# Kernel optimization log

Measured on AMD Instinct MI355X. Metric: run time of the kernel, lower is better.

Reference implementation:

```python
import jax, jax.numpy as jnp
from jax import lax
import numpy as np

D_MODEL = 1024
BATCH = 8
SEQ = 4096
DEPTH = 1
DEC_BATCH = 128
DEC_SEQ = 8
PAST_LEN = 16384

SW_HEADS = 8
SW_KV_HEADS = 2
SW_GROUP = SW_HEADS // SW_KV_HEADS
SW_HEAD_DIM = 64
WINDOW = 128
SW_BLOCK = 128
HG_HEADS = 4
HG_KEY_DIM = 128
HG_VAL_DIM = 128
HG_CHUNK = 64
MEM_LEN = 256
MX_HEADS = 4
MX_HEAD_DIM = 128

SW_Q = SW_HEADS * SW_HEAD_DIM
SW_KV = SW_KV_HEADS * SW_HEAD_DIM
HG_K = HG_HEADS * HG_KEY_DIM
HG_V = HG_HEADS * HG_VAL_DIM
MX_W = MX_HEADS * MX_HEAD_DIM
N_BRANCH = 3
IN_SIZES = (SW_Q, SW_KV, SW_KV, HG_K, HG_K, HG_V, HG_V, MX_W, N_BRANCH * D_MODEL)
IN_WIDTH = sum(IN_SIZES)
IN_OFFSETS = tuple(int(o) for o in np.cumsum(IN_SIZES)[:-1])
D_FF = ((8 * D_MODEL + 3 * 256 - 1) // (3 * 256)) * 256
ALPHA = (2.0 * DEPTH) ** 0.25
BETA = (8.0 * DEPTH) ** -0.25
LN_EPS = 1e-5
RMS_EPS = 1e-6


def layer_norm(x, w, b):
    xf = x.astype(jnp.float32)
    mu = jnp.mean(xf, axis=-1, keepdims=True)
    var = jnp.mean(jnp.square(xf - mu), axis=-1, keepdims=True)
    return ((xf - mu) * lax.rsqrt(var + LN_EPS) * w.astype(jnp.float32) + b.astype(jnp.float32)).astype(x.dtype)


def alibi_slopes(n):
    return 2.0 ** (-8.0 * jnp.arange(1, n + 1, dtype=jnp.float32) / n)


def sink_attention(q, k, v, dist, valid, sinks):
    s = jnp.einsum('bnqkgd,bnskd->bnkgqs', q, k, preferred_element_type=jnp.float32) * (SW_HEAD_DIM ** -0.5)
    slopes = alibi_slopes(SW_HEADS).reshape(SW_KV_HEADS, SW_GROUP)[:, :, None, None]
    s = s - slopes * dist[:, None, None].astype(jnp.float32)
    s = jnp.where(valid[:, None, None], s, -jnp.inf)
    sink = sinks.astype(jnp.float32).reshape(SW_KV_HEADS, SW_GROUP)[:, :, None, None]
    m = jnp.maximum(jnp.max(s, axis=-1, keepdims=True), sink)
    p = jnp.exp(s - m)
    denom = jnp.sum(p, axis=-1, keepdims=True) + jnp.exp(sink - m)
    return jnp.einsum('bnkgqs,bnskd->bnqkgd', (p / denom).astype(v.dtype), v)


def window_attention_prompt(q, k, v, sinks):
    B, T = q.shape[:2]
    nb = T // SW_BLOCK
    qb = q.reshape(B, nb, SW_BLOCK, SW_KV_HEADS, SW_GROUP, SW_HEAD_DIM)

    def with_prev(a):
        a = a.reshape(B, nb, SW_BLOCK, SW_KV_HEADS, SW_HEAD_DIM)
        prev = jnp.concatenate([jnp.zeros_like(a[:, :1]), a[:, :-1]], axis=1)
        return jnp.concatenate([prev, a], axis=2)

    kk, vv = with_prev(k), with_prev(v)
    blk = jnp.arange(nb)[:, None] * SW_BLOCK
    qpos = blk + jnp.arange(SW_BLOCK)[None]
    kpos = blk - SW_BLOCK + jnp.arange(2 * SW_BLOCK)[None]
    dist = qpos[:, :, None] - kpos[:, None, :]
    valid = (dist >= 0) & (dist < WINDOW) & (kpos[:, None, :] >= 0)
    o = sink_attention(qb, kk, vv, dist, valid, sinks)
    return o.reshape(B, T, SW_Q)


def window_attention_sample(q, k, v, k_buf, v_buf, sinks):
    B, T = q.shape[:2]
    W = k_buf.shape[1]
    kk = jnp.concatenate([k_buf, k], axis=1)
    vv = jnp.concatenate([v_buf, v], axis=1)
    qpos = PAST_LEN + jnp.arange(T)
    kpos = jnp.concatenate([PAST_LEN - W + jnp.arange(W), PAST_LEN + jnp.arange(T)])
    dist = (qpos[:, None] - kpos[None, :])[None]
    valid = (dist >= 0) & (dist < WINDOW)
    o = sink_attention(q.reshape(B, 1, T, SW_KV_HEADS, SW_GROUP, SW_HEAD_DIM),
                       kk[:, None], vv[:, None], dist, valid, sinks)
    return o.reshape(B, T, SW_Q), kk[:, -W:], vv[:, -W:]


def hgrn2_chunkwise(q, k, v, logf, s0):
    B, T = q.shape[:2]
    C = min(HG_CHUNK, T)
    nc = -(-T // C)
    pad = nc * C - T

    def blocks(a):
        a = jnp.pad(a, ((0, 0), (0, pad), (0, 0), (0, 0)))
        return a.reshape(B, nc, C, a.shape[2], a.shape[3]).transpose(1, 0, 3, 2, 4)

    causal = jnp.tril(jnp.ones((C, C), dtype=bool))[:, :, None]

    def step(S, inp):
        qc, kc, vc, gc = inp
        b = jnp.cumsum(gc, axis=2)
        o_inter = jnp.einsum('bhtd,bhde->bhte', qc * jnp.exp(b), S)
        diff = b[:, :, :, None, :] - b[:, :, None, :, :]
        decay = jnp.exp(jnp.where(causal, diff, -jnp.inf))
        A = jnp.einsum('bhtd,bhsd,bhtsd->bhts', qc, kc, decay)
        o = o_inter + jnp.einsum('bhts,bhse->bhte', A, vc)
        b_last = b[:, :, -1:, :]
        S_new = jnp.exp(b_last[:, :, 0, :])[..., None] * S + jnp.einsum('bhsd,bhse->bhde', kc * jnp.exp(b_last - b), vc)
        return S_new, o

    S_fin, o = lax.scan(step, s0, (blocks(q), blocks(k), blocks(v), blocks(logf)))
    o = o.transpose(1, 0, 3, 2, 4).reshape(B, nc * C, q.shape[2], v.shape[3])[:, :T]
    return o, S_fin


def memory_attention(q, mem_k, mem_v):
    B, T = q.shape[:2]
    s = jnp.einsum('bthd,bshd->bhts', q, mem_k, preferred_element_type=jnp.float32) * (MX_HEAD_DIM ** -0.5)
    p = jax.nn.softmax(s, axis=-1)
    return jnp.einsum('bhts,bshd->bthd', p.astype(mem_v.dtype), mem_v).reshape(B, T, MX_W)


def decoder_layer(x, k_buf, v_buf, hg_s0, mem_k, mem_v, lw):
    B, T, _ = x.shape
    f32 = jnp.float32
    proj = x @ lw['w_in']
    sq, sk, sv, hq, hf, hi, hg, mq, gl = jnp.split(proj, IN_OFFSETS, axis=-1)
    sq = sq.reshape(B, T, SW_HEADS, SW_HEAD_DIM)
    sk = sk.reshape(B, T, SW_KV_HEADS, SW_HEAD_DIM)
    sv = sv.reshape(B, T, SW_KV_HEADS, SW_HEAD_DIM)
    if k_buf is None:
        o_sw = window_attention_prompt(sq, sk, sv, lw['sinks'])
        new_k, new_v = sk[:, T - WINDOW:], sv[:, T - WINDOW:]
    else:
        o_sw, new_k, new_v = window_attention_sample(sq, sk, sv, k_buf, v_buf, lw['sinks'])
    lb = lw['hg_lb']
    f = lb + (1.0 - lb) * jax.nn.sigmoid(hf.astype(f32))
    hshape = (B, T, HG_HEADS, HG_KEY_DIM)
    q_h = jax.nn.silu(hq.astype(f32)).reshape(hshape)
    k_h = (1.0 - f).reshape(hshape)
    logf = jnp.log(f).reshape(hshape)
    v_h = hi.astype(f32).reshape(B, T, HG_HEADS, HG_VAL_DIM)
    s0 = jnp.zeros((B, HG_HEADS, HG_KEY_DIM, HG_VAL_DIM), f32) if hg_s0 is None else hg_s0.astype(f32)
    o_h, s_fin = hgrn2_chunkwise(q_h, k_h, v_h, logf, s0)
    o_h = o_h * lax.rsqrt(jnp.mean(jnp.square(o_h), axis=-1, keepdims=True) + RMS_EPS) * lw['hg_norm_w'].astype(f32)
    o_h = (o_h.reshape(B, T, HG_V) * jax.nn.silu(hg.astype(f32))).astype(x.dtype)
    o_m = memory_attention(mq.reshape(B, T, MX_HEADS, MX_HEAD_DIM), mem_k, mem_v)
    g = jax.nn.sigmoid(gl.astype(f32)).reshape(B, T, N_BRANCH, D_MODEL).astype(x.dtype)
    mix = (g[:, :, 0] * (o_sw @ lw['w_up_sw'])
           + g[:, :, 1] * (o_h @ lw['w_up_hg'])
           + g[:, :, 2] * (o_m @ lw['w_up_mx']))
    h = layer_norm(ALPHA * x + mix @ lw['w_o'], lw['ln1_w'], lw['ln1_b'])
    ff_gate, ff_up = jnp.split(h @ lw['w_ffn_in'], 2, axis=-1)
    y = layer_norm(ALPHA * h + (jax.nn.silu(ff_gate) * ff_up) @ lw['w_ffn_out'], lw['ln2_w'], lw['ln2_b'])
    return y, new_k, new_v, s_fin


def setup_inputs(seed: int = 0) -> dict:
    key = jax.random.key(seed)
    ks = jax.random.split(key, 26)

    def nrm(k, shape, scale=1.0):
        return jax.random.normal(k, shape, jnp.float32) * scale

    win_buf = min(WINDOW, PAST_LEN)
    return {
        'x_prompt': nrm(ks[0], (BATCH, SEQ, D_MODEL)),
        'x_sample': nrm(ks[1], (DEC_BATCH, DEC_SEQ, D_MODEL)),
        'cache_k_win': nrm(ks[2], (DEPTH, DEC_BATCH, win_buf, SW_KV_HEADS, SW_HEAD_DIM)),
        'cache_v_win': nrm(ks[3], (DEPTH, DEC_BATCH, win_buf, SW_KV_HEADS, SW_HEAD_DIM)),
        'state_hgrn': nrm(ks[4], (DEPTH, DEC_BATCH, HG_HEADS, HG_KEY_DIM, HG_VAL_DIM), 0.5),
        'cache_mem_k': nrm(ks[5], (DEPTH, DEC_BATCH, MEM_LEN, MX_HEADS, MX_HEAD_DIM)),
        'cache_mem_v': nrm(ks[6], (DEPTH, DEC_BATCH, MEM_LEN, MX_HEADS, MX_HEAD_DIM)),
        'mem_prompt': nrm(ks[7], (BATCH, MEM_LEN, D_MODEL)),
        'ln0_w': 1.0 + nrm(ks[8], (D_MODEL,), 0.02),
        'ln0_b': nrm(ks[9], (D_MODEL,), 0.02),
        'w_in': nrm(ks[10], (DEPTH, D_MODEL, IN_WIDTH), D_MODEL ** -0.5),
        'w_up_sw': nrm(ks[11], (DEPTH, SW_Q, D_MODEL), SW_Q ** -0.5),
        'w_up_hg': nrm(ks[12], (DEPTH, HG_V, D_MODEL), HG_V ** -0.5),
        'w_up_mx': nrm(ks[13], (DEPTH, MX_W, D_MODEL), MX_W ** -0.5),
        'sw_sinks': nrm(ks[14], (DEPTH, SW_HEADS), 0.5),
        'hg_lower_bound': nrm(ks[15], (DEPTH + 1, HG_K), 0.1),
        'hg_norm_w': 1.0 + nrm(ks[16], (DEPTH, HG_VAL_DIM), 0.02),
        'w_mem_kv': nrm(ks[17], (DEPTH, D_MODEL, 2 * MX_W), D_MODEL ** -0.5),
        'w_o': nrm(ks[18], (DEPTH, D_MODEL, D_MODEL), BETA * D_MODEL ** -0.5),
        'ln1_w': 1.0 + nrm(ks[19], (DEPTH, D_MODEL), 0.02),
        'ln1_b': nrm(ks[20], (DEPTH, D_MODEL), 0.02),
        'w_ffn_in': nrm(ks[21], (DEPTH, D_MODEL, 2 * D_FF), D_MODEL ** -0.5),
        'w_ffn_out': nrm(ks[22], (DEPTH, D_FF, D_MODEL), BETA * D_FF ** -0.5),
        'ln2_w': 1.0 + nrm(ks[23], (DEPTH, D_MODEL), 0.02),
        'ln2_b': nrm(ks[24], (DEPTH, D_MODEL), 0.02),
    }


def reference(x_prompt, x_sample, cache_k_win, cache_v_win, state_hgrn, cache_mem_k, cache_mem_v, mem_prompt,
              ln0_w, ln0_b, w_in, w_up_sw, w_up_hg, w_up_mx, sw_sinks, hg_lower_bound, hg_norm_w, w_mem_kv,
              w_o, ln1_w, ln1_b, w_ffn_in, w_ffn_out, ln2_w, ln2_b):
    lower = jnp.cumsum(jax.nn.softmax(hg_lower_bound.astype(jnp.float32), axis=0), axis=0)
    xp = layer_norm(x_prompt, ln0_w, ln0_b)
    xs = layer_norm(x_sample, ln0_w, ln0_b)
    bp = mem_prompt.shape[0]
    kp_l, vp_l, sp_l, mkp_l, mvp_l, ks_l, vs_l, ss_l = [], [], [], [], [], [], [], []
    for l in range(DEPTH):
        lw = {'w_in': w_in[l], 'w_up_sw': w_up_sw[l], 'w_up_hg': w_up_hg[l], 'w_up_mx': w_up_mx[l],
              'sinks': sw_sinks[l], 'hg_lb': lower[l], 'hg_norm_w': hg_norm_w[l], 'w_o': w_o[l],
              'ln1_w': ln1_w[l], 'ln1_b': ln1_b[l], 'w_ffn_in': w_ffn_in[l], 'w_ffn_out': w_ffn_out[l],
              'ln2_w': ln2_w[l], 'ln2_b': ln2_b[l]}
        mkv = (mem_prompt @ w_mem_kv[l]).reshape(bp, MEM_LEN, 2, MX_HEADS, MX_HEAD_DIM)
        mk, mv = mkv[:, :, 0], mkv[:, :, 1]
        xp, kp, vp, sp = decoder_layer(xp, None, None, None, mk, mv, lw)
        xs, ks_, vs_, ss = decoder_layer(xs, cache_k_win[l], cache_v_win[l], state_hgrn[l],
                                         cache_mem_k[l], cache_mem_v[l], lw)
        kp_l.append(kp); vp_l.append(vp); sp_l.append(sp); mkp_l.append(mk); mvp_l.append(mv)
# ... rest of the reference not shown
```

## Files before the change

### kernel.hip

```cpp
#include <hip/hip_runtime.h>
#include <hip/hip_cooperative_groups.h>
#include <cstdio>
#include <cstdint>
namespace cg = cooperative_groups;

#define LAS __attribute__((address_space(3)))
typedef unsigned short bf16_t;
typedef short bf16x8 __attribute__((ext_vector_type(8)));
typedef short s16x4 __attribute__((ext_vector_type(4)));
typedef float f32x4 __attribute__((ext_vector_type(4)));
typedef float f32x2 __attribute__((ext_vector_type(2)));
typedef float f32x16 __attribute__((ext_vector_type(16)));
typedef unsigned u32x4 __attribute__((ext_vector_type(4)));
typedef unsigned u32x2 __attribute__((ext_vector_type(2)));
typedef __bf16 bfv2 __attribute__((ext_vector_type(2)));
#define DI __device__ __forceinline__

constexpr int DM = 1024, BATCH = 8, SEQ = 4096, DECB = 128, DECS = 8;
constexpr int MP = BATCH * SEQ, MS = DECB * DECS, MT = MP + MS;
constexpr int NPJ = 6400;
constexpr int C_SQ = 0, C_SK = 512, C_HQ = 768, C_HF = 1280, C_HI = 1792, C_HG = 2304, C_MQ = 2816, C_GL = 3328;
constexpr int C_MIX = 3328, C_Z = 0, C_H = 1024, C_ACT = 2048;
constexpr int DFF = 2816;
constexpr float ALPHA = 1.189207115f;
constexpr float LOG2E = 1.4426950408889634f;
constexpr size_t O_YP = 0, O_YS = 33554432, O_KWP = 34603008, O_VWP = 34734080, O_SP = 34865152, O_MKP = 35389440, O_MVP = 36438016,
                 O_KWS = 37486592, O_VWS = 39583744, O_SS = 41680896;
constexpr size_t S_WTIN = 0, S_WTMKV = 13107200, S_WTUP = 15204352, S_WTO = 18350080, S_WTF1 = 20447232, S_WTF2 = 31981568,
                 S_XN = 37748736, S_MKB = 111149056, S_MVT = 113246208, S_VTSW = 115343360, S_LB = 123731968, S_KSW = 123736064;
constexpr size_t W_PROJ = 0, W_HST = 432537600, W_HD = 466092032, W_BAR = 466354176, W_ZP = 466370560, W_END = 466370560 + 8388608;

DI unsigned pk2(float lo, float hi) { f32x2 v = {lo, hi}; bfv2 b = __builtin_convertvector(v, bfv2); return __builtin_bit_cast(unsigned, b); }
DI bf16_t f2bf(float x) { return (bf16_t)(pk2(x, 0.f) & 0xffffu); }
DI float bf2f(bf16_t b) { return __uint_as_float(((unsigned)b) << 16); }
DI float bflo(unsigned w) { return __uint_as_float(w << 16); }
DI float bfhi(unsigned w) { return __uint_as_float(w & 0xffff0000u); }
DI float fexp2(float x) { return __builtin_amdgcn_exp2f(x); }
DI float fexp(float x) { return __builtin_amdgcn_exp2f(x * LOG2E); }
DI float frcp(float x) { return __builtin_amdgcn_rcpf(x); }
DI float fsigmoid(float x) { return frcp(1.0f + fexp(-x)); }
DI float fsilu(float x) { return x * fsigmoid(x); }
DI float flog(float x) { return __builtin_amdgcn_logf(x) * 0.6931471805599453f; }
DI u32x4 pack8(f32x4 a, f32x4 b) { u32x4 w; w.x = pk2(a[0], a[1]); w.y = pk2(a[2], a[3]); w.z = pk2(b[0], b[1]); w.w = pk2(b[2], b[3]); return w; }
DI bf16x8 ld8f_bf(const float* p) { const f32x4 a = __builtin_nontemporal_load((const f32x4*)p), b = __builtin_nontemporal_load((const f32x4*)(p + 4));     return __builtin_bit_cast(bf16x8, pack8(a, b)); }

namespace pg8 {
constexpr int BM = 256, BK = 64, HALF = 128, HTB = HALF * BK * 2, STAGE_BYTES = 8 * HTB, NXCD = 8, WGM = 8;
__host__ __device__ __forceinline__ int lds_byte(int r, int c) { const int st = (r >> 4) * 2 + (c >> 5), rr = r & 15, cc = c & 31, ob = rr * 64 + cc * 2; return st * 1024 + (ob ^ (((ob >> 9) & 1) << 5)); }
__host__ __device__ __forceinline__ void stage_rc(int b, int& R, int& C) { const int st = b / 1024, sb = b % 1024, swz = sb ^ (((sb >> 9) & 1) << 5); R = (st >> 1) * 16 + swz / 64; C = (st & 1) * 32 + (swz % 64) / 2; }
__host__ __device__ __forceinline__ int perm32(int rho) { const int n = rho >> 4, i = rho & 15; return 8 * (i >> 2) + 4 * n + (i & 3); }
struct Unit { int pm, pn, k; };
DI void swz_tile(int L, int nM, int nN, int& pm, int& pn) {
    const int nwg = nM * nN; int wgid = L; { const int q = nwg / NXCD, r = nwg % NXCD, xcd = wgid % NXCD, off = wgid / NXCD; wgid = (xcd < r ? xcd * (q + 1) : r * (q + 1) + (xcd - r) * q) + off; }
    const int nig = WGM * nN, gid = wgid / nig, fm = gid * WGM, gsz = (nM - fm) < WGM ? (nM - fm) : WGM;
    pm = fm + ((wgid % nig) % gsz); pn = (wgid % nig) / gsz;
}
template <class Epi, class Sched>
DI void gemm_phase(LAS unsigned char* lds, const Sched& S, const Epi& E) {
    const int tid = threadIdx.x, wid = __builtin_amdgcn_readfirstlane(tid >> 6), lane = tid & 63, wr = wid >> 2, wc = wid & 3, fr = lane & 15, fq = lane >> 4;
    const int K = S.K, lda = S.lda, ldb = S.ldb(), nt = K / BK;
    unsigned voffA[2], voffB[2];
#pragma unroll
    for (int i = 0; i < 2; ++i) { int R, C; stage_rc(tid * 16 + i * 8192, R, C); const int Rb = (R & ~31) + perm32(R & 31);
        voffA[i] = (unsigned)(R * lda + C) * 2u; voffB[i] = (unsigned)(Rb * ldb + C) * 2u; }
    const size_t kstep = (size_t)(BK * 2);
    const size_t hstepA = (size_t)HALF * lda * 2, hstepB = (size_t)HALF * ldb * 2;
    const unsigned ldsw = (unsigned)wid * 1024u;
    const int aoff = lds_byte(wr * 64 + fr, fq * 8), boff = lds_byte(wc * 32 + fr, fq * 8);
#define PG8_SA(b, h) (((b) * 2 + (h)) * HTB)
#define PG8_SB(b, h) ((4 + (b) * 2 + (h)) * HTB)
#define PG8_STAGE(bufoff, gbase, voff) do { _Pragma("unroll") for (int _i = 0; _i < 2; ++_i) \
        __builtin_amdgcn_global_load_lds((const unsigned*)((const char*)(gbase) + (voff)[_i]), (LAS unsigned*)(lds + (bufoff) + ldsw + _i * 8192), 16, 0, 0); } while (0)
#define PG8_LDA(dst, b, h) do { _Pragma("unroll") for (int m = 0; m < 4; ++m) _Pragma("unroll") for (int k = 0; k < 2; ++k) dst[m][k] = *(const LAS bf16x8*)(lds + PG8_SA(b, h) + aoff + m * 2048 + k * 1024); } while (0)
#define PG8_LDB(dst, b, h) do { _Pragma("unroll") for (int n = 0; n < 2; ++n) _Pragma("unroll") for (int k = 0; k < 2; ++k) dst[n][k] = *(const LAS bf16x8*)(lds + PG8_SB(b, h) + boff + n * 2048 + k * 1024); } while (0)
#define PG8_MMA(ai, bj, At, Bt) do { __builtin_amdgcn_s_setprio(1); _Pragma("unroll") for (int m = 0; m < 4; ++m) _Pragma("unroll") for (int n = 0; n < 2; ++n) _Pragma("unroll") for (int k = 0; k < 2; ++k) \
        acc[ai][bj][m][n] = __builtin_amdgcn_mfma_f32_16x16x32_bf16(Bt[n][k], At[m][k], acc[ai][bj][m][n], 0, 0, 0); __builtin_amdgcn_s_setprio(0); } while (0)
#define PG8_WAIT_V(n) asm volatile("s_waitcnt vmcnt(" #n ")" ::: "memory")
// ... 149 lines not shown
#pragma unroll
        for (int ai = 0; ai < 2; ++ai)
#pragma unroll
            for (int m = 0; m < 4; ++m) { const int row = u.pm * 256 + ai * 128 + wr * 64 + m * 16 + fr;
                bf16_t* prow = proj + (size_t)row * NPJ + pn * 256 + wc * 32 + fq * 8;
#pragma unroll
                for (int bj = 0; bj < 2; ++bj) { f32x4 v0 = acc[ai][bj][m][0], v1 = acc[ai][bj][m][1];
                    if (pn == 2) {
                        const int kvh = wc >> 1, d = (wc & 1) * 32 + fq * 8;
                        float* o = nullptr;
                        if (row >= MP) { const int bs = (row - MP) >> 3, t = (row - MP) & 7; o = out + (bj ? O_VWS : O_KWS) + ((size_t)(bs * 128 + 120 + t) * 2 + kvh) * 64 + d; }
                        else { const int t = row & 4095; if (t >= 3968) o = out + (bj ? O_VWP : O_KWP) + ((size_t)((row >> 12) * 128 + t - 3968) * 2 + kvh) * 64 + d; }
                        if (o) { *(f32x4*)o = v0; *(f32x4*)(o + 4) = v1; }
                        if (row < MP) { const int tt = row & 4095, bk = ((row >> 12) * 2 + kvh);
                            if (bj == 0) *(u32x4*)(ksw + ((((((size_t)bk * 128 + (tt >> 5)) * 4 + (d >> 4)) * 2 + ((d >> 3) & 1)) * 32 + (tt & 31)) * 8)) = pack8(v0, v1);
                            else { const int w16 = tt & 15; bf16_t* t = vtsw + (((((size_t)bk * 256 + (tt >> 4)) * 2 + ((w16 >> 2) & 1)) * 64 + d) * 8) + (w16 & 3) + 4 * (w16 >> 3);
#pragma unroll
                                for (int j = 0; j < 4; ++j) { t[j * 8] = f2bf(v0[j]); t[(4 + j) * 8] = f2bf(v1[j]); } } }
                        continue;
                    }
                    if (pn < 2) { v0 *= 0.125f * LOG2E; v1 *= 0.125f * LOG2E; }
                    else if (pn < 5 || (pn >= 9 && pn < 11)) {
#pragma unroll
                        for (int j = 0; j < 4; ++j) { v0[j] = fsilu(v0[j]); v1[j] = fsilu(v1[j]); } }
                    else if (pn < 7) { const f32x4 l0 = lbv[bj][0], l1 = lbv[bj][1];
#pragma unroll
                        for (int j = 0; j < 4; ++j) { v0[j] = flog(l0[j] + (1.0f - l0[j]) * fsigmoid(v0[j])); v1[j] = flog(l1[j] + (1.0f - l1[j]) * fsigmoid(v1[j])); } }
                    else if (pn < 9) {}
                    else if (pn < 13) { v0 *= 0.08838834764831845f * LOG2E; v1 *= 0.08838834764831845f * LOG2E; }
                    else {
#pragma unroll
                        for (int j = 0; j < 4; ++j) { v0[j] = fsigmoid(v0[j]); v1[j] = fsigmoid(v1[j]); } }
                    const u32x4 w8 = pack8(v0, v1);
                    if (mode == 0) __builtin_nontemporal_store(w8, (u32x4*)(prow + bj * 128)); else asm volatile("" :: "v"(w8));
                } }
    }
};
struct EpiUp {
    bf16_t* proj; bool dry;
    DI void operator()(Acc& acc, const Unit& u, int wr, int wc, int fr, int fq) const {
        asm volatile("" : "+v"(fr), "+v"(fq));
        bf16_t* base = proj + (size_t)(u.pm * 256 + wr * 64 + fr) * NPJ + C_GL + u.pn * 256 + wc * 32 + fq * 8;
        {
            u32x4 g[2][4][2];
#pragma unroll
            for (int ai = 0; ai < 2; ++ai)
#pragma unroll
                for (int m = 0; m < 4; ++m)
#pragma unroll
                    for (int bj = 0; bj < 2; ++bj) g[ai][m][bj] = *(const u32x4*)(base + (size_t)(ai * 128 + m * 16) * NPJ + u.k * 1024 + bj * 128);
#pragma unroll
            for (int ai = 0; ai < 2; ++ai)
#pragma unroll
                for (int m = 0; m < 4; ++m)
#pragma unroll
                    for (int bj = 0; bj < 2; ++bj) { const u32x4 q = g[ai][m][bj]; f32x4& v0 = acc[ai][bj][m][0]; f32x4& v1 = acc[ai][bj][m][1];
                        v0[0] *= bflo(q.x); v0[1] *= bfhi(q.x); v0[2] *= bflo(q.y); v0[3] *= bfhi(q.y); v1[0] *= bflo(q.z); v1[1] *= bfhi(q.z); v1[2] *= bflo(q.w); v1[3] *= bfhi(q.w); }
        }
        if (u.k > 0) {
            u32x4 g[2][4][2];
#pragma unroll
            for (int ai = 0; ai < 2; ++ai)
#pragma unroll
                for (int m = 0; m < 4; ++m)
#pragma unroll
                    for (int bj = 0; bj < 2; ++bj) g[ai][m][bj] = *(const u32x4*)(base + (size_t)(ai * 128 + m * 16) * NPJ + bj * 128);
#pragma unroll
// ... 203 lines not shown
    DI void post_s(f32x16& s, int tl, int r, int h) const { const float sl = fexp2(-(float)(kvh * 4 + (r >> 3) + 1)) * LOG2E;
#pragma unroll
        for (int i = 0; i < 16; ++i) { const int dist = 128 + (r & 7) - (32 * tl + crow(i, h)); s[i] = (dist >= 0 && dist < 128) ? s[i] - sl * (float)dist : -INFINITY; } }
    DI void ostore(int r, int d, u32x2 w) const { if (!dry) *(u32x2*)(proj + (size_t)(MP + b * 8 + (r & 7)) * NPJ + C_SQ + (kvh * 4 + (r >> 3)) * 64 + d) = w; }
};
struct AttMemP {
    static constexpr int D = 128, NCH = 8; static constexpr bool VSPLIT = false;
    bf16_t* qo; const bf16_t* kb; const bf16_t* vb; bool dry;
    DI AttMemP(bf16_t* proj, const bf16_t* mk, const bf16_t* mvt, int b, int hd, int g, bool dry_) {
        const int lane = threadIdx.x & 63, r = lane & 31, h = lane >> 5, bh = b * 4 + hd;
        qo = proj + (size_t)(b * 4096 + 32 * g + r) * NPJ + C_MQ + hd * 128; kb = mk + (size_t)bh * (8 * 4096) + h * 256 + r * 8; vb = mvt + (size_t)bh * (16 * 2048) + h * 1024 + r * 8; dry = dry_; }
    DI bf16x8 qfrag(int, int d0) const { return *(const bf16x8*)(qo + d0); }
    DI float m_init(int) const { return -INFINITY; }
    DI float l_init() const { return 0.0f; }
    DI int cbeg() const { return 0; }
    DI int tile(int c) const { return c; }
    DI bf16x8 kfrag_t(int tl, int kk) const { return *(const bf16x8*)(kb + (size_t)tl * 4096 + kk * 512); }
    DI bf16x8 vfrag_t(int tl, int s2, int dd) const { return *(const bf16x8*)(vb + (size_t)tl * 4096 + s2 * 2048 + dd * 256); }
    DI void init_s(f32x16& s, int) const { zero16(s); }
    DI void post_s(f32x16&, int, int, int) const {}
    DI void ostore(int, int d, u32x2 w) const { if (!dry) *(u32x2*)(qo + d) = w; }
};
struct AttMemS {
    static constexpr int D = 128, NCH = 8; static constexpr bool VSPLIT = true;
    bf16_t* proj; const float* mk; const float* mv; int b, hd; bool dry;
    DI bf16x8 qfrag(int r, int d0) const { return *(const bf16x8*)(proj + (size_t)(MP + b * 8 + (r & 7)) * NPJ + C_MQ + hd * 128 + d0); }
    DI float m_init(int) const { return -INFINITY; }
    DI float l_init() const { return 0.0f; }
    DI int cbeg() const { return 0; }
    DI int tile(int c) const { return c; }
    DI bf16x8 kfrag_t(int tl, int kk) const { const int lane = threadIdx.x & 63; return ld8f_bf(mk + ((size_t)(b * 256 + 32 * tl + (lane & 31)) * 4 + hd) * 128 + 16 * kk + 8 * (lane >> 5)); }
    DI bf16x8 vfrag_t(int tl, int s2, int dd) const { const int lane = threadIdx.x & 63; const float* p = mv + ((size_t)(b * 256 + 32 * tl + 16 * s2 + 4 * (lane >> 5)) * 4 + hd) * 128 + 32 * dd + (lane & 31); f32x4 a, c;
#pragma unroll
        for (int j = 0; j < 4; ++j) { a[j] = __builtin_nontemporal_load(p + (size_t)j * 512); c[j] = __builtin_nontemporal_load(p + (size_t)(8 + j) * 512); }
        return __builtin_bit_cast(bf16x8, pack8(a, c)); }
    DI void init_s(f32x16& s, int) const { zero16(s); }
    DI void post_s(f32x16&, int, int, int) const {}
    DI void ostore(int r, int d, u32x2 w) const { if (r < 8 && !dry) *(u32x2*)(proj + (size_t)(MP + b * 8 + r) * NPJ + C_MQ + hd * 128 + d) = w; }
};

constexpr int HQ_OFF = 0, HK_OFF = 17408, HKT_OFF = 34816, HVT_OFF = 53248, HA_OFF = 71680, HD_OFF = 80896, HBP_OFF = 81408, HSS_OFF = 83456, HRS_OFF = 85504;
constexpr int HOB_OFF = 85760, OBP = 132;
constexpr int QP = 136, TP = 72;
template <bool OUT> DI void hgrn_item(LAS unsigned char* lds, bf16_t* proj, float* hst, float* hdv, const float* normw, int item, bool dry) {
    const int tid = threadIdx.x, lane = tid & 63, w = __builtin_amdgcn_readfirstlane(tid >> 6);
    const int b = item >> 6, h = (item >> 4) & 3, c = item & 15;
    const int d = tid & 127, tq = tid >> 7;
    LAS bf16_t* Qt = (LAS bf16_t*)(lds + HQ_OFF); LAS bf16_t* Kt = (LAS bf16_t*)(lds + HK_OFF); LAS bf16_t* KtT = (LAS bf16_t*)(lds + HKT_OFF);
    LAS bf16_t* VT = (LAS bf16_t*)(lds + HVT_OFF); LAS bf16_t* Ab = (LAS bf16_t*)(lds + HA_OFF);
    LAS float* Dv = (LAS float*)(lds + HD_OFF); LAS float* bpart = (LAS float*)(lds + HBP_OFF); LAS float* ssq = (LAS float*)(lds + HSS_OFF); LAS float* rsd = (LAS float*)(lds + HRS_OFF);
    const int e16 = lane & 15, rq = lane >> 4;
    f32x4 st[8];
    float* hs = hst + (size_t)item * 16384 + (size_t)(w * 8) * 256 + lane * 4;
    if (OUT) {
#pragma unroll
        for (int i = 0; i < 8; ++i) st[i] = *(const f32x4*)(hs + i * 256);
    } else {
#pragma unroll
        for (int i = 0; i < 8; ++i) st[i] = (f32x4){0.f, 0.f, 0.f, 0.f};
    }
    float btot = 0.f;
    unsigned rg[8], rqv[8], rvv[8];
#define HG_LOAD(SC) do { const size_t r0_ = (size_t)b * 4096 + c * 256 + (SC) * 64 + tq * 16; const bf16_t* pg_ = proj + r0_ * NPJ + h * 128 + d; \
        _Pragma("unroll") for (int i = 0; i < 8; ++i) { const bf16_t* p0_ = pg_ + (size_t)(2 * i) * NPJ; const bf16_t* p1_ = p0_ + NPJ; \
            rg[i] = (unsigned)p0_[C_HF] | ((unsigned)p1_[C_HF] << 16); rvv[i] = (unsigned)p0_[C_HI] | ((unsigned)p1_[C_HI] << 16); \
            if (OUT) rqv[i] = (unsigned)p0_[C_HQ] | ((unsigned)p1_[C_HQ] << 16); } } while (0)
    HG_LOAD(0);
// ... 92 lines not shown
                if (!dry) *(u32x4*)(proj + (row0 + tt) * NPJ + C_HQ + h * 128 + e0) = pack8(y0, y1); }
        }
    }
    if (!OUT) {
#pragma unroll
        for (int i = 0; i < 8; ++i) *(f32x4*)(hs + i * 256) = st[i];
        if (tq == 0) hdv[(size_t)item * 128 + d] = fexp(btot);
    }
}
DI void hgrn_scan(float* hst, const float* hdv, float* out, int gt, bool dry) {
    const int bh = gt >> 12, rem = gt & 4095, w = rem >> 9, tile = (rem >> 6) & 7, lane = rem & 63;
    const int d0 = 16 * tile + 4 * (lane >> 4), e = 16 * w + (lane & 15);
    f32x4 S = {0.f, 0.f, 0.f, 0.f};
#pragma unroll 4
    for (int c = 0; c < 16; ++c) { const int item = bh * 16 + c; float* p = hst + (size_t)item * 16384 + (size_t)(w * 8 + tile) * 256 + lane * 4;
        const f32x4 loc = *(const f32x4*)p; const f32x4 dv = *(const f32x4*)(hdv + (size_t)item * 128 + d0);
        if (!dry) *(f32x4*)p = S; S = dv * S + loc; }
#pragma unroll
    for (int r = 0; r < 4; ++r) out[O_SP + ((size_t)bh * 128 + d0 + r) * 128 + e] = S[r];
}
DI void hgrn_sample_item(LAS unsigned char* lds, bf16_t* proj, const float* state, float* out, const float* normw, int item, bool dry) {
    const int tid = threadIdx.x, lane = tid & 63, w = tid >> 6;
    const int b = item >> 2, h = item & 3, e = tid & 127, dq = tid >> 7;
    LAS float* F = (LAS float*)lds;
    LAS float* Kk = F + 1024;
    LAS float* Q = Kk + 1024;
    LAS float* V = Q + 1024;
    LAS float* OP = V + 1024;
    for (int i = tid; i < 1024; i += 512) { const int t = i >> 7, dd = i & 127; const bf16_t* pr = proj + (size_t)(MP + b * 8 + t) * NPJ + h * 128 + dd;
        const float f = fexp(bf2f(pr[C_HF])); F[i] = f; Kk[i] = 1.0f - f; Q[i] = bf2f(pr[C_HQ]); V[i] = bf2f(pr[C_HI]); }
    float S[32];
    const float* sp = state + ((size_t)(b * 4 + h) * 128 + dq * 32) * 128 + e;
#pragma unroll
    for (int i = 0; i < 32; ++i) S[i] = __builtin_nontemporal_load(sp + (size_t)i * 128);
    __syncthreads();
#pragma unroll 1
    for (int t = 0; t < 8; ++t) { const float v = V[t * 128 + e]; float op = 0.f;
#pragma unroll
        for (int i = 0; i < 32; ++i) { const int dd = dq * 32 + i; S[i] = F[t * 128 + dd] * S[i] + Kk[t * 128 + dd] * v; op += Q[t * 128 + dd] * S[i]; }
        OP[(t * 4 + dq) * 128 + e] = op; }
    float* so = out + O_SS + ((size_t)(b * 4 + h) * 128 + dq * 32) * 128 + e;
#pragma unroll
    for (int i = 0; i < 32; ++i) __builtin_nontemporal_store(S[i], so + (size_t)i * 128);
    __syncthreads();
    {
        const int t = w; float o0 = 0.f, o1 = 0.f;
#pragma unroll
        for (int q = 0; q < 4; ++q) { o0 += OP[(t * 4 + q) * 128 + lane]; o1 += OP[(t * 4 + q) * 128 + 64 + lane]; }
        float ss = o0 * o0 + o1 * o1;
#pragma unroll
        for (int x = 1; x < 64; x <<= 1) ss += __shfl_xor(ss, x);
        const float rs = __builtin_amdgcn_rsqf(ss * (1.0f / 128.0f) + 1e-6f);
        bf16_t* pr = proj + (size_t)(MP + b * 8 + t) * NPJ + h * 128;
        const float g0 = bf2f(pr[C_HG + lane]), g1 = bf2f(pr[C_HG + 64 + lane]);
        __syncthreads();
        if (!dry) { pr[C_HQ + lane] = f2bf(o0 * rs * normw[lane] * g0); pr[C_HQ + 64 + lane] = f2bf(o1 * rs * normw[64 + lane] * g1); }
    }
    __syncthreads();
}

DI float wave_sum(float v) {
#pragma unroll
    for (int o = 1; o < 64; o <<= 1) v += __shfl_xor(v, o);
    return v;
}
DI void transpose_item(const float* W, int K, int N, bf16_t* WT, int k0, int n0, int drow0, LAS float* scr, int lane) {
#pragma unroll 8
    for (int i = 0; i < 32; ++i) { const int kk = 2 * i + (lane >> 5); scr[kk * 33 + (lane & 31)] = __builtin_nontemporal_load(W + (size_t)(k0 + kk) * N + n0 + (lane & 31)); }
    asm volatile("s_waitcnt lgkmcnt(0)" ::: "memory");
    const int c = lane & 7;
#pragma unroll
    for (int j = 0; j < 4; ++j) { const int n = (lane >> 3) + 8 * j; const LAS float* s = scr + (8 * c) * 33 + n;
        u32x4 o; o.x = pk2(s[0 * 33], s[1 * 33]); o.y = pk2(s[2 * 33], s[3 * 33]); o.z = pk2(s[4 * 33], s[5 * 33]); o.w = pk2(s[6 * 33], s[7 * 33]);
        *(u32x4*)(WT + (size_t)(drow0 + n) * K + k0 + 8 * c) = o; }
    asm volatile("s_waitcnt lgkmcnt(0)" ::: "memory");
}
DI void ln_row_f32_to_bf16(const float* x, const float* w, const float* bb, bf16_t* o, int lane) {
    const f32x4* xr = (const f32x4*)x + lane; f32x4 v[4]; float s = 0.f;
#pragma unroll
    for (int j = 0; j < 4; ++j) { v[j] = __builtin_nontemporal_load(xr + 64 * j); s += (v[j][0] + v[j][1]) + (v[j][2] + v[j][3]); }
    const float mean = wave_sum(s) * (1.f / 1024.f); float s2 = 0.f;
#pragma unroll
    for (int j = 0; j < 4; ++j) { v[j] = v[j] - mean; s2 += (v[j][0] * v[j][0] + v[j][1] * v[j][1]) + (v[j][2] * v[j][2] + v[j][3] * v[j][3]); }
    const float rstd = __builtin_amdgcn_rsqf(wave_sum(s2) * (1.f / 1024.f) + 1e-5f);
#pragma unroll
    for (int j = 0; j < 4; ++j) { const f32x4 ww = ((const f32x4*)w)[64 * j + lane], bv = ((const f32x4*)bb)[64 * j + lane]; const f32x4 y = v[j] * rstd * ww + bv;
        u32x2 p; p.x = pk2(y[0], y[1]); p.y = pk2(y[2], y[3]); ((u32x2*)o)[64 * j + lane] = p; }
}
template <bool F32OUT> DI void ln_row_bf16(const bf16_t* z, const float* w, const float* bb, void* o, int lane) {
    float v[16]; float s = 0.f;
#pragma unroll
    for (int j = 0; j < 2; ++j) { const u32x4 p = *(const u32x4*)(z + 512 * j + 8 * lane);
        v[8 * j + 0] = bflo(p.x); v[8 * j + 1] = bfhi(p.x); v[8 * j + 2] = bflo(p.y); v[8 * j + 3] = bfhi(p.y); v[8 * j + 4] = bflo(p.z); v[8 * j + 5] = bfhi(p.z); v[8 * j + 6] = bflo(p.w); v[8 * j + 7] = bfhi(p.w); }
#pragma unroll
    for (int i = 0; i < 16; ++i) s += v[i];
    const float mean = wave_sum(s) * (1.f / 1024.f); float s2 = 0.f;
#pragma unroll
    for (int i = 0; i < 16; ++i) { v[i] -= mean; s2 += v[i] * v[i]; }
    const float rstd = __builtin_amdgcn_rsqf(wave_sum(s2) * (1.f / 1024.f) + 1e-5f);
#pragma unroll
    for (int j = 0; j < 2; ++j) { const int c = 512 * j + 8 * lane; const f32x4 w0 = *(const f32x4*)(w + c), w1 = *(const f32x4*)(w + c + 4), b0 = *(const f32x4*)(bb + c), b1 = *(const f32x4*)(bb + c + 4);
        f32x4 y0, y1;
#pragma unroll
        for (int i = 0; i < 4; ++i) { y0[i] = v[8 * j + i] * rstd * w0[i] + b0[i]; y1[i] = v[8 * j + 4 + i] * rstd * w1[i] + b1[i]; }
        if (F32OUT) { __builtin_nontemporal_store(y0, (f32x4*)((float*)o + c)); __builtin_nontemporal_store(y1, (f32x4*)((float*)o + c + 4)); }
        else *(u32x4*)((bf16_t*)o + c) = pack8(y0, y1); }
}

#define XB_TMO      128
#define XB_XCNT(j)  (256  + 64 * (j))
#define XB_XSUB(j)  (1280 + 64 * (j))
#define XB_XGEN(j)  (2304 + 64 * (j))
#define XB_TOP      3328
#define XB_TOPGEN   3392
#define XCD_BAR_WORDS 3456
#define XB_SPIN_CAP (1u << 18)

__device__ __forceinline__ unsigned xb_ld(unsigned* p)              { return __hip_atomic_load(p, __ATOMIC_RELAXED, __HIP_MEMORY_SCOPE_AGENT); }
__device__ __forceinline__ unsigned xb_add(unsigned* p, unsigned v) { return __hip_atomic_fetch_add(p, v, __ATOMIC_RELAXED, __HIP_MEMORY_SCOPE_AGENT); }
__device__ __forceinline__ unsigned xb_xcc_id() { return (unsigned)__builtin_amdgcn_s_getreg((3 << 11) | 20) & 0xFu; }
#define XB_SPIN(cond, bar) do { unsigned _sp = 0; while (cond) { __builtin_amdgcn_s_sleep(1); \
    if ((++_sp & 255u) == 0u) { if (xb_ld(&(bar)[XB_TMO])) break; if (_sp > XB_SPIN_CAP) { atomicAdd(&(bar)[XB_TMO], 1u); break; } } } } while (0)

struct XcdBarrier {
    unsigned* bar; unsigned x;
    volatile LAS unsigned* st;
};

__device__ __forceinline__ XcdBarrier xcd_barrier_post(unsigned* bar, volatile LAS unsigned* st) {
    XcdBarrier b; b.bar = bar; b.x = xb_xcc_id(); b.st = st;
    if (threadIdx.x == 0) (void)xb_add(&bar[XB_XCNT(b.x)], 1u);
    return b;
}
__device__ __forceinline__ void xcd_barrier_complete(unsigned* bar, unsigned x, unsigned& nloc, unsigned& nx) {
    const unsigned G = gridDim.x * gridDim.y * gridDim.z;
    unsigned sum, cnt, mine, sp = 0u;
    for (;;) {
        sum = 0u; cnt = 0u; mine = 0u;
// ... 24 lines not shown
            if (og + 1u == (tg + 1u) * nx) xb_add(&bar[XB_TOPGEN], 1u);
            else XB_SPIN(xb_ld(&bar[XB_TOPGEN]) == tg, bar);
            __builtin_amdgcn_fence(__ATOMIC_ACQUIRE, "agent");
            xb_add(&bar[XB_XGEN(b.x)], 1u);
            asm volatile("s_waitcnt vmcnt(0)" ::: "memory");
        } else {
            XB_SPIN(xb_ld(&bar[XB_XGEN(b.x)]) == gen, bar);
            __builtin_amdgcn_fence(__ATOMIC_ACQUIRE, "agent");
            asm volatile("s_waitcnt vmcnt(0)" ::: "memory");
        }
    }
    __syncthreads();
}


DI void ln_row_sample(const bf16_t* hrow, const float* z0, const float* z1, const float* w, const float* bb, float* o, int lane) {
    float v[16]; float s = 0.f;
#pragma unroll
    for (int j = 0; j < 2; ++j) { const int c = 512 * j + 8 * lane; const u32x4 p = *(const u32x4*)(hrow + c);
        const f32x4 a0 = *(const f32x4*)(z0 + c), a1 = *(const f32x4*)(z0 + c + 4), b0 = *(const f32x4*)(z1 + c), b1 = *(const f32x4*)(z1 + c + 4);
        v[8 * j + 0] = ALPHA * bflo(p.x) + a0[0] + b0[0]; v[8 * j + 1] = ALPHA * bfhi(p.x) + a0[1] + b0[1]; v[8 * j + 2] = ALPHA * bflo(p.y) + a0[2] + b0[2]; v[8 * j + 3] = ALPHA * bfhi(p.y) + a0[3] + b0[3];
        v[8 * j + 4] = ALPHA * bflo(p.z) + a1[0] + b1[0]; v[8 * j + 5] = ALPHA * bfhi(p.z) + a1[1] + b1[1]; v[8 * j + 6] = ALPHA * bflo(p.w) + a1[2] + b1[2]; v[8 * j + 7] = ALPHA * bfhi(p.w) + a1[3] + b1[3]; }
#pragma unroll
    for (int i = 0; i < 16; ++i) s += v[i];
    const float mean = wave_sum(s) * (1.f / 1024.f); float s2 = 0.f;
#pragma unroll
    for (int i = 0; i < 16; ++i) { v[i] -= mean; s2 += v[i] * v[i]; }
    const float rstd = __builtin_amdgcn_rsqf(wave_sum(s2) * (1.f / 1024.f) + 1e-5f);
#pragma unroll
    for (int j = 0; j < 2; ++j) { const int c = 512 * j + 8 * lane; const f32x4 w0 = *(const f32x4*)(w + c), w1 = *(const f32x4*)(w + c + 4), b0 = *(const f32x4*)(bb + c), b1 = *(const f32x4*)(bb + c + 4);
        f32x4 y0, y1;
#pragma unroll
        for (int i = 0; i < 4; ++i) { y0[i] = v[8 * j + i] * rstd * w0[i] + b0[i]; y1[i] = v[8 * j + 4 + i] * rstd * w1[i] + b1[i]; }
        __builtin_nontemporal_store(y0, (f32x4*)(o + c)); __builtin_nontemporal_store(y1, (f32x4*)(o + c + 4)); }
}
constexpr int LDS_BYTES = 131072 + 1024;
__global__ void __launch_bounds__(512, 2) fwd_kernel(Params P) {
    extern __shared__ __attribute__((aligned(16))) unsigned char lds_raw[];
    LAS unsigned char* lds = (LAS unsigned char*)lds_raw;
    cg::grid_group grid = cg::this_grid();
    volatile LAS unsigned* bst = (volatile LAS unsigned*)(lds + 131072 + 512);
    if (threadIdx.x < 2) bst[threadIdx.x] = 0u;
    __syncthreads();
    XcdBarrier xbar = xcd_barrier_post((unsigned*)(P.ws + W_BAR), bst);
    const int tid = threadIdx.x, lane = tid & 63, wave = __builtin_amdgcn_readfirstlane(tid >> 6);
    const int G = gridDim.x, cu = blockIdx.x;
    const int gw = cu * 8 + wave, NGW = G * 8;
    unsigned char* sc = (unsigned char*)P.out;
    bf16_t* WT_IN = (bf16_t*)(sc + S_WTIN); bf16_t* WT_UP = (bf16_t*)(sc + S_WTUP); bf16_t* WT_O = (bf16_t*)(sc + S_WTO); bf16_t* WT_F1 = (bf16_t*)(sc + S_WTF1); bf16_t* WT_F2 = (bf16_t*)(sc + S_WTF2);
    bf16_t* XN = (bf16_t*)(sc + S_XN); bf16_t* MKB = (bf16_t*)(sc + S_MKB); bf16_t* MVT = (bf16_t*)(sc + S_MVT); bf16_t* VTSW = (bf16_t*)(sc + S_VTSW); bf16_t* KSW = (bf16_t*)(sc + S_KSW); float* LB = (float*)(sc + S_LB);
    bf16_t* PROJ = (bf16_t*)(P.ws + W_PROJ); float* HST = (float*)(P.ws + W_HST); float* HDV = (float*)(P.ws + W_HD);
    const int lo = P.ph_lo, hi = P.ph_hi;
#ifndef ATT_MASK
#define ATT_MASK 15
#endif
#ifndef PHASE_MASK
#define PHASE_MASK 0x1fff
#endif
#define IN(k) (((PHASE_MASK >> (k)) & 1) && lo <= (k) && (k) < hi)
#ifndef DUP_MASK
#define DUP_MASK 0
#endif
#ifndef PROBE_P8
#define PROBE_P8 0
#endif
#ifndef PROBE_P1
#define PROBE_P1 0
#endif
#ifndef ATT_DRY_MASK
#define ATT_DRY_MASK 31
#endif
#define REPS(k) for (int rep_ = 0, nrep_ = 1 + ((DUP_MASK >> (k)) & 1); rep_ < nrep_; ++rep_)
#define DRY (rep_ + 1 < nrep_)
#define SEAM(k) do { if (IN(k) && IN((k) + 1)) { if (P.ph_lo < 0) grid.sync(); else xcd_barrier(xbar); } } while (0)

    if (IN(0)) REPS(0) {
        LAS float* scr = (LAS float*)(lds + wave * 8704);
        constexpr int IT_IN = 16 * 200, IT_MKV = 16 * 32, IT_UP = 8 * 32, IT_O = 16 * 32, IT_F1 = 16 * 176, IT_F2 = 44 * 32;
        constexpr int NIT = IT_IN + IT_MKV + 3 * IT_UP + IT_O + IT_F1 + IT_F2;
        for (int it = gw; it < NIT; it += NGW) {
            int r = it;
            if (r < IT_IN) { const int kb = r / 200, nb = r % 200; transpose_item(P.in[I_WIN], 1024, 6400, WT_IN, 64 * kb, 32 * nb, 32 * nb, scr, lane); continue; } r -= IT_IN;
            if (r < IT_MKV) { const int kb = r / 32, nb = r % 32; transpose_item(P.in[I_WMKV], 1024, 1024, WT_IN, 64 * kb, 32 * nb, 6400 + 32 * nb, scr, lane); continue; } r -= IT_MKV;
            if (r < 3 * IT_UP) { const int k = r / IT_UP, q = r % IT_UP, kb = q / 32, nb = q % 32; transpose_item(P.in[I_WSW + k], 512, 1024, WT_UP + (size_t)k * 1024 * 512, 64 * kb, 32 * nb, 32 * nb, scr, lane); continue; } r -= 3 * IT_UP;
            if (r < IT_O) { const int kb = r / 32, nb = r % 32; transpose_item(P.in[I_WO], 1024, 1024, WT_O, 64 * kb, 32 * nb, 32 * nb, scr, lane); continue; } r -= IT_O;
            if (r < IT_F1) { const int kb = r / 176, nb = r % 176; const int n0 = 32 * nb; const int drow = n0 < DFF ? (n0 / 128) * 256 + (n0 % 128) : ((n0 - DFF) / 128) * 256 + 128 + ((n0 - DFF) % 128);
                transpose_item(P.in[I_WF1], 1024, 5632, WT_F1, 64 * kb, n0, drow, scr, lane); continue; } r -= IT_F1;
            { const int kb = r / 32, nb = r % 32; transpose_item(P.in[I_WF2], 2816, 1024, WT_F2, 64 * kb, 32 * nb, 32 * nb, scr, lane); }
        }
        for (int m = gw; m < MT; m += NGW) { const float* x = m < MP ? P.in[I_XP] + (size_t)m * 1024 : P.in[I_XS] + (size_t)(m - MP) * 1024; ln_row_f32_to_bf16(x, P.in[I_LN0W], P.in[I_LN0B], XN + (size_t)m * 1024, lane); }
        for (int m = gw; m < 2048; m += NGW) { const f32x4* xr = (const f32x4*)(P.in[I_MEM] + (size_t)m * 1024) + lane; u32x2* o = (u32x2*)(XN + (size_t)(MT + m) * 1024) + lane;
#pragma unroll
            for (int j = 0; j < 4; ++j) { const f32x4 v = __builtin_nontemporal_load(xr + 64 * j); u32x2 p; p.x = pk2(v[0], v[1]); p.y = pk2(v[2], v[3]); o[64 * j] = p; } }
        for (int i = cu * 512 + tid; i < 128 * 120 * 32; i += G * 512) { const int q = i & 31, j = (i >> 5) % 120, b = (i >> 5) / 120;
            const size_t src = ((size_t)(b * 128 + j + 8) * 128) + q * 4, dst = ((size_t)(b * 128 + j) * 128) + q * 4;
            *(f32x4*)(P.out + O_KWS + dst) = *(const f32x4*)(P.in[I_CK] + src); *(f32x4*)(P.out + O_VWS + dst) = *(const f32x4*)(P.in[I_CV] + src); }
        if (cu == 0) { const float a0 = P.in[I_LBND][tid], a1 = P.in[I_LBND][512 + tid]; LB[tid] = frcp(1.0f + fexp(a1 - a0)); }
    }
    SEAM(0);
    if (IN(1)) REPS(1) {
        SchedIn S{1024, 1024, G, cu, (const char*)XN, (const char*)WT_IN};
#if PROBE_P1 == 1
        if (DRY) { EpiNull E0; pg8::gemm_phase(lds, S, E0); } else
#elif PROBE_P1 == 2
        if (DRY) { EpiIn E0{PROJ, P.out, LB, MKB, MVT, VTSW, KSW, 1}; pg8::gemm_phase(lds, S, E0); } else
#endif
        { EpiIn E{PROJ, P.out, LB, MKB, MVT, VTSW, KSW, 0}; pg8::gemm_phase(lds, S, E); }
    }
    SEAM(1);
    LAS unsigned* qctr = (LAS unsigned*)(lds + 131072 + 528);
#define ATT_Q_RESET() do { __syncthreads(); if (tid == 0) *qctr = 0u; __syncthreads(); } while (0)
#define ATT_Q_NEXT() __builtin_amdgcn_readfirstlane(lane == 0 ? (int)__hip_atomic_fetch_add(qctr, 1u, __ATOMIC_RELAXED, __HIP_MEMORY_SCOPE_WORKGROUP) : 0)
    if (IN(2)) REPS(2) {
        for (int it = cu; it < 512; it += G) { hgrn_item<false>(lds, PROJ, HST, HDV, P.in[I_HNW], it, DRY); __syncthreads(); }
        for (int it = cu; it < 512; it += G) hgrn_sample_item(lds, PROJ, P.in[I_ST], P.out, P.in[I_HNW], it, DRY);
        ATT_Q_RESET();
        for (int it = ATT_Q_NEXT() * G + cu; it < 768; it = ATT_Q_NEXT() * G + cu) {
            if (it < 512) { AttMemS t{PROJ, P.in[I_CMK], P.in[I_CMV], it >> 2, it & 3, DRY}; attn_item(t); }
            else { const int r = it - 512; AttSwS t{PROJ, P.in[I_CK], P.in[I_CV], P.out + O_KWS, P.out + O_VWS, P.in[I_SINK], r >> 1, r & 1, DRY}; attn_item(t); }
        }
    }
    SEAM(2);
#define ATT_RUN(LO, HI, WS) do { const int ws_ = (WS), W_ = 240 * 16 + 16 * ws_, ns_ = cu < 16 ? ws_ : 16; ATT_Q_RESET(); \
        for (;;) { const int j_ = ATT_Q_NEXT(), q_ = j_ % ns_, it_ = (LO) + (j_ / ns_) * W_ + (cu < 16 ? 3840 + cu + 16 * q_ : (cu - 16) + 240 * q_); if (it_ >= (HI)) break; \
            if (it_ < 4096) { AttMemP t(PROJ, MKB, MVT, it_ >> 9, (it_ >> 7) & 3, it_ & 127, DRY); attn_item(t); } \
            else { const int r_ = it_ - 4096, hd_ = (r_ >> 7) & 7; AttSwP t(PROJ, VTSW, KSW, r_ >> 10, hd_, r_ & 127, fexp2(-(float)(hd_ + 1)) * LOG2E, P.in[I_SINK][hd_] * LOG2E, DRY); attn_item(t); } } } while (0)
    constexpr int ATT_SPLIT = 9000, ATT_TOTAL = 12288;
    if (IN(3)) REPS(3) {
        if (cu >= 16) for (int gt = (cu - 16) * 512 + tid; gt < 131072; gt += (G - 16) * 512) hgrn_scan(HST, HDV, P.out, gt, DRY);
        if (cu < 16) { SchedUpS S{512, NPJ, 128 + (cu >> 2), cu & 3, (const char*)PROJ, (const char*)WT_UP}; EpiUp E{PROJ, DRY}; pg8::gemm_phase(lds, S, E); }
        ATT_RUN(0, ATT_SPLIT, 1);
    }
    SEAM(3);
    if (IN(4)) REPS(4) {
        if (cu < 16) { SchedOne S{1024, NPJ, 128 + (cu >> 2), cu & 3, (const char*)(PROJ + C_MIX), (const char*)WT_O}; EpiRes E{PROJ, XN, 1024}; pg8::gemm_phase(lds, S, E); }
        ATT_RUN(ATT_SPLIT, ATT_TOTAL, 2);
    }
    SEAM(4);
    if (IN(5)) REPS(5) {
        for (int it = cu; it < 512; it += G) { hgrn_item<true>(lds, PROJ, HST, HDV, P.in[I_HNW], it, DRY); __syncthreads(); }
// ... 54 lines not shown
```

Before: 1.623 ms.

## Defer non-input weight transposes into phase 1 tail; drop nontemporal hints

Phase 0 now transposes only the input-projection and memory-KV weights. The up, output and FFN weight transposes move to after the phase-1 GEMM on blocks with cu >= 4, so they can fill the GEMM's tail imbalance before the grid barrier. Separately, every nontemporal load and store becomes a plain access, letting data stay in cache. The risk is that the deferred transposes lengthen phase 1 if the GEMM has no idle tail, and that plain stores pollute the cache.

```diff
diff --git a/kernel.hip b/kernel.hip
--- a/kernel.hip
+++ b/kernel.hip
@@ -42,7 +42,7 @@
 DI float fsilu(float x) { return x * fsigmoid(x); }
 DI float flog(float x) { return __builtin_amdgcn_logf(x) * 0.6931471805599453f; }
 DI u32x4 pack8(f32x4 a, f32x4 b) { u32x4 w; w.x = pk2(a[0], a[1]); w.y = pk2(a[2], a[3]); w.z = pk2(b[0], b[1]); w.w = pk2(b[2], b[3]); return w; }
-DI bf16x8 ld8f_bf(const float* p) { const f32x4 a = __builtin_nontemporal_load((const f32x4*)p), b = __builtin_nontemporal_load((const f32x4*)(p + 4));     return __builtin_bit_cast(bf16x8, pack8(a, b)); }
+DI bf16x8 ld8f_bf(const float* p) { const f32x4 a = *(const f32x4*)p, b = *(const f32x4*)(p + 4); return __builtin_bit_cast(bf16x8, pack8(a, b)); }
 
 namespace pg8 {
 constexpr int BM = 256, BK = 64, HALF = 128, HTB = HALF * BK * 2, STAGE_BYTES = 8 * HTB, NXCD = 8, WGM = 8;
@@ -258,7 +258,7 @@
 #pragma unroll
                         for (int j = 0; j < 4; ++j) { v0[j] = fsigmoid(v0[j]); v1[j] = fsigmoid(v1[j]); } }
                     const u32x4 w8 = pack8(v0, v1);
-                    if (mode == 0) __builtin_nontemporal_store(w8, (u32x4*)(prow + bj * 128)); else asm volatile("" :: "v"(w8));
+                    if (mode == 0) *(u32x4*)(prow + bj * 128) = w8; else asm volatile("" :: "v"(w8));
                 } }
     }
 };
@@ -528,7 +528,7 @@
     DI bf16x8 kfrag_t(int tl, int kk) const { const int lane = threadIdx.x & 63; return ld8f_bf(mk + ((size_t)(b * 256 + 32 * tl + (lane & 31)) * 4 + hd) * 128 + 16 * kk + 8 * (lane >> 5)); }
     DI bf16x8 vfrag_t(int tl, int s2, int dd) const { const int lane = threadIdx.x & 63; const float* p = mv + ((size_t)(b * 256 + 32 * tl + 16 * s2 + 4 * (lane >> 5)) * 4 + hd) * 128 + 32 * dd + (lane & 31); f32x4 a, c;
 #pragma unroll
-        for (int j = 0; j < 4; ++j) { a[j] = __builtin_nontemporal_load(p + (size_t)j * 512); c[j] = __builtin_nontemporal_load(p + (size_t)(8 + j) * 512); }
+        for (int j = 0; j < 4; ++j) { a[j] = p[(size_t)j * 512]; c[j] = p[(size_t)(8 + j) * 512]; }
         return __builtin_bit_cast(bf16x8, pack8(a, c)); }
     DI void init_s(f32x16& s, int) const { zero16(s); }
     DI void post_s(f32x16&, int, int, int) const {}
@@ -687,7 +687,7 @@
     float S[32];
     const float* sp = state + ((size_t)(b * 4 + h) * 128 + dq * 32) * 128 + e;
 #pragma unroll
-    for (int i = 0; i < 32; ++i) S[i] = __builtin_nontemporal_load(sp + (size_t)i * 128);
+    for (int i = 0; i < 32; ++i) S[i] = sp[(size_t)i * 128];
     __syncthreads();
 #pragma unroll 1
     for (int t = 0; t < 8; ++t) { const float v = V[t * 128 + e]; float op = 0.f;
@@ -696,7 +696,7 @@
         OP[(t * 4 + dq) * 128 + e] = op; }
     float* so = out + O_SS + ((size_t)(b * 4 + h) * 128 + dq * 32) * 128 + e;
 #pragma unroll
-    for (int i = 0; i < 32; ++i) __builtin_nontemporal_store(S[i], so + (size_t)i * 128);
+    for (int i = 0; i < 32; ++i) so[(size_t)i * 128] = S[i];
     __syncthreads();
     {
         const int t = w; float o0 = 0.f, o1 = 0.f;
@@ -721,7 +721,7 @@
 }
 DI void transpose_item(const float* W, int K, int N, bf16_t* WT, int k0, int n0, int drow0, LAS float* scr, int lane) {
 #pragma unroll 8
-    for (int i = 0; i < 32; ++i) { const int kk = 2 * i + (lane >> 5); scr[kk * 33 + (lane & 31)] = __builtin_nontemporal_load(W + (size_t)(k0 + kk) * N + n0 + (lane & 31)); }
+    for (int i = 0; i < 32; ++i) { const int kk = 2 * i + (lane >> 5); scr[kk * 33 + (lane & 31)] = W[(size_t)(k0 + kk) * N + n0 + (lane & 31)]; }
     asm volatile("s_waitcnt lgkmcnt(0)" ::: "memory");
     const int c = lane & 7;
 #pragma unroll
@@ -733,7 +733,7 @@
 DI void ln_row_f32_to_bf16(const float* x, const float* w, const float* bb, bf16_t* o, int lane) {
     const f32x4* xr = (const f32x4*)x + lane; f32x4 v[4]; float s = 0.f;
 #pragma unroll
-    for (int j = 0; j < 4; ++j) { v[j] = __builtin_nontemporal_load(xr + 64 * j); s += (v[j][0] + v[j][1]) + (v[j][2] + v[j][3]); }
+    for (int j = 0; j < 4; ++j) { v[j] = xr[64 * j]; s += (v[j][0] + v[j][1]) + (v[j][2] + v[j][3]); }
     const float mean = wave_sum(s) * (1.f / 1024.f); float s2 = 0.f;
 #pragma unroll
     for (int j = 0; j < 4; ++j) { v[j] = v[j] - mean; s2 += (v[j][0] * v[j][0] + v[j][1] * v[j][1]) + (v[j][2] * v[j][2] + v[j][3] * v[j][3]); }
@@ -758,7 +758,7 @@
         f32x4 y0, y1;
 #pragma unroll
         for (int i = 0; i < 4; ++i) { y0[i] = v[8 * j + i] * rstd * w0[i] + b0[i]; y1[i] = v[8 * j + 4 + i] * rstd * w1[i] + b1[i]; }
-        if (F32OUT) { __builtin_nontemporal_store(y0, (f32x4*)((float*)o + c)); __builtin_nontemporal_store(y1, (f32x4*)((float*)o + c + 4)); }
+        if (F32OUT) { *(f32x4*)((float*)o + c) = y0; *(f32x4*)((float*)o + c + 4) = y1; }
         else *(u32x4*)((bf16_t*)o + c) = pack8(y0, y1); }
 }
 
@@ -849,7 +849,7 @@
         f32x4 y0, y1;
 #pragma unroll
         for (int i = 0; i < 4; ++i) { y0[i] = v[8 * j + i] * rstd * w0[i] + b0[i]; y1[i] = v[8 * j + 4 + i] * rstd * w1[i] + b1[i]; }
-        __builtin_nontemporal_store(y0, (f32x4*)(o + c)); __builtin_nontemporal_store(y1, (f32x4*)(o + c + 4)); }
+        *(f32x4*)(o + c) = y0; *(f32x4*)(o + c + 4) = y1; }
 }
 constexpr int LDS_BYTES = 131072 + 1024;
 __global__ void __launch_bounds__(512, 2) fwd_kernel(Params P) {
@@ -894,21 +894,16 @@
     if (IN(0)) REPS(0) {
         LAS float* scr = (LAS float*)(lds + wave * 8704);
         constexpr int IT_IN = 16 * 200, IT_MKV = 16 * 32, IT_UP = 8 * 32, IT_O = 16 * 32, IT_F1 = 16 * 176, IT_F2 = 44 * 32;
-        constexpr int NIT = IT_IN + IT_MKV + 3 * IT_UP + IT_O + IT_F1 + IT_F2;
+        constexpr int NIT = IT_IN + IT_MKV;
         for (int it = gw; it < NIT; it += NGW) {
             int r = it;
             if (r < IT_IN) { const int kb = r / 200, nb = r % 200; transpose_item(P.in[I_WIN], 1024, 6400, WT_IN, 64 * kb, 32 * nb, 32 * nb, scr, lane); continue; } r -= IT_IN;
-            if (r < IT_MKV) { const int kb = r / 32, nb = r % 32; transpose_item(P.in[I_WMKV], 1024, 1024, WT_IN, 64 * kb, 32 * nb, 6400 + 32 * nb, scr, lane); continue; } r -= IT_MKV;
-            if (r < 3 * IT_UP) { const int k = r / IT_UP, q = r % IT_UP, kb = q / 32, nb = q % 32; transpose_item(P.in[I_WSW + k], 512, 1024, WT_UP + (size_t)k * 1024 * 512, 64 * kb, 32 * nb, 32 * nb, scr, lane); continue; } r -= 3 * IT_UP;
-            if (r < IT_O) { const int kb = r / 32, nb = r % 32; transpose_item(P.in[I_WO], 1024, 1024, WT_O, 64 * kb, 32 * nb, 32 * nb, scr, lane); continue; } r -= IT_O;
-            if (r < IT_F1) { const int kb = r / 176, nb = r % 176; const int n0 = 32 * nb; const int drow = n0 < DFF ? (n0 / 128) * 256 + (n0 % 128) : ((n0 - DFF) / 128) * 256 + 128 + ((n0 - DFF) % 128);
-                transpose_item(P.in[I_WF1], 1024, 5632, WT_F1, 64 * kb, n0, drow, scr, lane); continue; } r -= IT_F1;
-            { const int kb = r / 32, nb = r % 32; transpose_item(P.in[I_WF2], 2816, 1024, WT_F2, 64 * kb, 32 * nb, 32 * nb, scr, lane); }
+            { const int kb = r / 32, nb = r % 32; transpose_item(P.in[I_WMKV], 1024, 1024, WT_IN, 64 * kb, 32 * nb, 6400 + 32 * nb, scr, lane); }
         }
         for (int m = gw; m < MT; m += NGW) { const float* x = m < MP ? P.in[I_XP] + (size_t)m * 1024 : P.in[I_XS] + (size_t)(m - MP) * 1024; ln_row_f32_to_bf16(x, P.in[I_LN0W], P.in[I_LN0B], XN + (size_t)m * 1024, lane); }
         for (int m = gw; m < 2048; m += NGW) { const f32x4* xr = (const f32x4*)(P.in[I_MEM] + (size_t)m * 1024) + lane; u32x2* o = (u32x2*)(XN + (size_t)(MT + m) * 1024) + lane;
 #pragma unroll
-            for (int j = 0; j < 4; ++j) { const f32x4 v = __builtin_nontemporal_load(xr + 64 * j); u32x2 p; p.x = pk2(v[0], v[1]); p.y = pk2(v[2], v[3]); o[64 * j] = p; } }
+            for (int j = 0; j < 4; ++j) { const f32x4 v = xr[64 * j]; u32x2 p; p.x = pk2(v[0], v[1]); p.y = pk2(v[2], v[3]); o[64 * j] = p; } }
         for (int i = cu * 512 + tid; i < 128 * 120 * 32; i += G * 512) { const int q = i & 31, j = (i >> 5) % 120, b = (i >> 5) / 120;
             const size_t src = ((size_t)(b * 128 + j + 8) * 128) + q * 4, dst = ((size_t)(b * 128 + j) * 128) + q * 4;
             *(f32x4*)(P.out + O_KWS + dst) = *(const f32x4*)(P.in[I_CK] + src); *(f32x4*)(P.out + O_VWS + dst) = *(const f32x4*)(P.in[I_CV] + src); }
@@ -923,6 +918,18 @@
         if (DRY) { EpiIn E0{PROJ, P.out, LB, MKB, MVT, VTSW, KSW, 1}; pg8::gemm_phase(lds, S, E0); } else
 #endif
         { EpiIn E{PROJ, P.out, LB, MKB, MVT, VTSW, KSW, 0}; pg8::gemm_phase(lds, S, E); }
+        if (cu >= 4) {
+            LAS float* scr = (LAS float*)(lds + wave * 8704);
+            constexpr int IT_UP = 8 * 32, IT_O = 16 * 32, IT_F1 = 16 * 176, IT_F2 = 44 * 32, NIT1 = 3 * IT_UP + IT_O + IT_F1 + IT_F2;
+            for (int it = (cu - 4) * 8 + wave; it < NIT1; it += (G - 4) * 8) {
+                int r = it;
+                if (r < 3 * IT_UP) { const int k = r / IT_UP, q = r % IT_UP, kb = q / 32, nb = q % 32; transpose_item(P.in[I_WSW + k], 512, 1024, WT_UP + (size_t)k * 1024 * 512, 64 * kb, 32 * nb, 32 * nb, scr, lane); continue; } r -= 3 * IT_UP;
+                if (r < IT_O) { const int kb = r / 32, nb = r % 32; transpose_item(P.in[I_WO], 1024, 1024, WT_O, 64 * kb, 32 * nb, 32 * nb, scr, lane); continue; } r -= IT_O;
+                if (r < IT_F1) { const int kb = r / 176, nb = r % 176; const int n0 = 32 * nb; const int drow = n0 < DFF ? (n0 / 128) * 256 + (n0 % 128) : ((n0 - DFF) / 128) * 256 + 128 + ((n0 - DFF) % 128);
+                    transpose_item(P.in[I_WF1], 1024, 5632, WT_F1, 64 * kb, n0, drow, scr, lane); continue; } r -= IT_F1;
+                { const int kb = r / 32, nb = r % 32; transpose_item(P.in[I_WF2], 2816, 1024, WT_F2, 64 * kb, 32 * nb, 32 * nb, scr, lane); }
+            }
+        }
     }
     SEAM(1);
     LAS unsigned* qctr = (LAS unsigned*)(lds + 131072 + 528);
```

Result: no change. 1.615 ms (-0.5%).
